# Optimization experiments

Hardware: AMD Instinct MI355X
Metric: run time of the kernel (lower is better)

The kernel has to match this reference:

```python
"""Two layers of a parallel-branch hybrid decoder trunk (Griffin-style gated merge).

Per layer (pre-RMSNorm, plain residual adds):
  h = RMSNorm(x)
  one combined input projection of h whose columns are partitioned into
    [MLA q-compression | MLA kv-compression + decoupled rope key |
     SWA-GQA q | SWA-GQA k | SWA-GQA v | memory cross-attn q | 3 branch gates]
  branch A: multi-head latent attention (DeepSeek-V3), causal, decoupled rotary key
  branch B: sliding-window (128) GQA with learned per-head sinks (gpt-oss), banded
            blocks, T5 relative-position bias (table shared by both layers)
  branch C: cross-attention (4 heads) into 256 memory tokens
  y = sum_b sigmoid(gate_b(h)) * (o_b @ W_o_b);  x += y @ W_out
  x += SquaredReLU-MLP(RMSNorm(x))
Final RMSNorm.

Inputs: x (BATCH, SEQ, D_MODEL) f32, mem (BATCH, 256, D_MODEL) f32, parameters.
Output: (BATCH, SEQ, D_MODEL).
"""
import math
import jax, jax.numpy as jnp
from jax import lax

D_MODEL = 1024
BATCH = 1
SEQ = 16384
DEPTH = 2

MLA_HEADS = 8
MLA_Q_LORA = 256
MLA_KV_LORA = 128
MLA_NOPE = 64
MLA_ROPE = 32
MLA_V = 64
Q_BLOCK = 128
ROPE_THETA = 10000.0
SWA_HEADS = 8
SWA_KV_HEADS = 2
SWA_HD = 64
WINDOW = 128
BLOCK = 128
REL_BUCKETS = 32
REL_MAX_DIST = 128
MEM_LEN = 256
MEM_HEADS = 4
MEM_HD = 128
N_BRANCH = 3
D_FF = 4 * D_MODEL
EPS = 1e-6

IN_SIZES = (
    MLA_Q_LORA,
    MLA_KV_LORA + MLA_ROPE,
    SWA_HEADS * SWA_HD,
    SWA_KV_HEADS * SWA_HD,
    SWA_KV_HEADS * SWA_HD,
    MEM_HEADS * MEM_HD,
    N_BRANCH * D_MODEL,
)
IN_COLS = sum(IN_SIZES)


def rms_norm(x, g):
    x32 = x.astype(jnp.float32)
    y = x32 * lax.rsqrt(jnp.mean(x32 * x32, axis=-1, keepdims=True) + EPS)
    return y.astype(x.dtype) * g


def split_points():
    pts, acc = [], 0
    for s in IN_SIZES[:-1]:
        acc += s
        pts.append(acc)
    return pts


def rope_tables(seq):
    pos = jnp.arange(seq, dtype=jnp.float32)
    inv = 1.0 / (ROPE_THETA ** (jnp.arange(0, MLA_ROPE, 2, dtype=jnp.float32) / MLA_ROPE))
    ang = pos[:, None] * inv[None, :]
    return jnp.cos(ang), jnp.sin(ang)


def apply_rope(t, cos, sin):
    cos = cos.astype(t.dtype)
    sin = sin.astype(t.dtype)
    t1, t2 = jnp.split(t, 2, axis=-1)
    return jnp.concatenate([t1 * cos - t2 * sin, t2 * cos + t1 * sin], axis=-1)


def t5_bucket(dist):
    """Causal (unidirectional) T5 bucket of non-negative distance q-k."""
    n = jnp.maximum(dist, 0)
    max_exact = REL_BUCKETS // 2
    nf = jnp.maximum(n, 1).astype(jnp.float32)
    large = max_exact + (jnp.log(nf / max_exact) / math.log(REL_MAX_DIST / max_exact)
                         * (REL_BUCKETS - max_exact)).astype(jnp.int32)
    large = jnp.minimum(large, REL_BUCKETS - 1)
    return jnp.where(n < max_exact, n, large)


def mla_attention(q_nope, q_rope, k_nope, k_rope, v):
    """Causal MLA over 128-query blocks.
    q_nope (B,S,H,NOPE), q_rope (B,S,H,ROPE), k_nope (B,S,H,NOPE), k_rope (B,S,ROPE) shared,
    v (B,S,H,V) -> (B,S,H*V)."""
    B, S = q_nope.shape[0], q_nope.shape[1]
    nb = S // Q_BLOCK
    scale = (MLA_NOPE + MLA_ROPE) ** -0.5
    k_pos = jnp.arange(S)

    def to_blocks(t):
        return jnp.moveaxis(t.reshape(B, nb, Q_BLOCK, *t.shape[2:]), 1, 0)

    def one_block(args):
        qn, qr, i = args
        s = (jnp.einsum('bqhd,bkhd->bhqk', qn, k_nope)
             + jnp.einsum('bqhd,bkd->bhqk', qr, k_rope)).astype(jnp.float32) * scale
        q_pos = i * Q_BLOCK + jnp.arange(Q_BLOCK)
        s = jnp.where(k_pos[None, :] <= q_pos[:, None], s, -jnp.inf)
        p = jax.nn.softmax(s, axis=-1).astype(v.dtype)
        return jnp.einsum('bhqk,bkhd->bqhd', p, v)

    out = lax.map(one_block, (to_blocks(q_nope), to_blocks(q_rope), jnp.arange(nb)))
    return jnp.moveaxis(out, 0, 1).reshape(B, S, MLA_HEADS * MLA_V)


def swa_attention(q, k, v, rel_bias, sinks):
    """Sliding-window GQA with T5 bias and per-head sink logits, banded blocks.
    q (B,S,SWA_HEADS,HD), k/v (B,S,SWA_KV_HEADS,HD), rel_bias (BUCKETS,SWA_HEADS),
    sinks (SWA_HEADS,) -> (B,S,SWA_HEADS*HD)."""
    B, S = q.shape[0], q.shape[1]
    nb = S // BLOCK
    G, R = SWA_KV_HEADS, SWA_HEADS // SWA_KV_HEADS
    qb = q.reshape(B, nb, BLOCK, G, R, SWA_HD)
    kb = k.reshape(B, nb, BLOCK, G, SWA_HD)
    vb = v.reshape(B, nb, BLOCK, G, SWA_HD)

    def with_prev(t):
        prev = jnp.pad(t, ((0, 0), (1, 0), (0, 0), (0, 0), (0, 0)))[:, :-1]
        return jnp.concatenate([prev, t], axis=2)

    kk, vv = with_prev(kb), with_prev(vb)
    s = jnp.einsum('bnqgrd,bnkgd->bngrqk', qb, kk).astype(jnp.float32) * (SWA_HD ** -0.5)

    qi = jnp.arange(BLOCK)[:, None]
    kj = jnp.arange(2 * BLOCK)[None, :]
    dist = qi + BLOCK - kj
    bias = rel_bias.astype(jnp.float32)[t5_bucket(dist)]
    bias = jnp.transpose(bias, (2, 0, 1)).reshape(G, R, BLOCK, 2 * BLOCK)
    band = (dist >= 0) & (dist < WINDOW)
    has_prev = (jnp.arange(nb) > 0)[:, None, None] | (kj >= BLOCK)[None]
    valid = band[None] & has_prev
    s = jnp.where(valid[None, :, None, None], s + bias, -jnp.inf)

    sink = jnp.broadcast_to(sinks.astype(jnp.float32).reshape(1, 1, G, R, 1, 1),
                            s.shape[:-1] + (1,))
    p = jax.nn.softmax(jnp.concatenate([s, sink], axis=-1), axis=-1)[..., :-1].astype(v.dtype)
    o = jnp.einsum('bngrqk,bnkgd->bnqgrd', p, vv)
    return o.reshape(B, S, SWA_HEADS * SWA_HD)


def mem_attention(q, km, vm):
    """Cross-attention into memory tokens. q (B,S,Hm,Dm), km/vm (B,M,Hm,Dm) -> (B,S,Hm*Dm)."""
    B, S = q.shape[0], q.shape[1]
    s = jnp.einsum('bshd,bmhd->bhsm', q, km).astype(jnp.float32) * (MEM_HD ** -0.5)
    p = jax.nn.softmax(s, axis=-1).astype(vm.dtype)
    return jnp.einsum('bhsm,bmhd->bshd', p, vm).reshape(B, S, MEM_HEADS * MEM_HD)


def setup_inputs(seed: int = 0) -> dict:
    key = jax.random.key(seed)
    ks = jax.random.split(key, 24)

    def nrm(k, shape, scale):
        return jax.random.normal(k, shape, jnp.float32) * scale

    def gain(k, shape):
        return 1.0 + 0.02 * jax.random.normal(k, shape, jnp.float32)

    L, D = DEPTH, D_MODEL
    return {
        "x": nrm(ks[0], (BATCH, SEQ, D), 1.0),
        "mem": nrm(ks[1], (BATCH, MEM_LEN, D), 1.0),
        "rel_bias": nrm(ks[2], (REL_BUCKETS, SWA_HEADS), 0.5),
        "attn_norm": gain(ks[3], (L, D)),
        "mem_norm": gain(ks[4], (L, D)),
        "w_in": nrm(ks[5], (L, D, IN_COLS), D ** -0.5),
        "b_gate": nrm(ks[6], (L, N_BRANCH * D), 0.02),
        "mla_q_norm": gain(ks[7], (L, MLA_Q_LORA)),
        "w_uq": nrm(ks[8], (L, MLA_Q_LORA, MLA_HEADS * (MLA_NOPE + MLA_ROPE)), MLA_Q_LORA ** -0.5),
        "mla_kv_norm": gain(ks[9], (L, MLA_KV_LORA)),
        "w_ukv": nrm(ks[10], (L, MLA_KV_LORA, MLA_HEADS * (MLA_NOPE + MLA_V)), MLA_KV_LORA ** -0.5),
        "attn_sinks": nrm(ks[11], (L, SWA_HEADS), 0.5),
        "w_mem_kv": nrm(ks[12], (L, D, 2 * MEM_HEADS * MEM_HD), D ** -0.5),
        "w_o_mla": nrm(ks[13], (L, MLA_HEADS * MLA_V, D), (MLA_HEADS * MLA_V) ** -0.5),
        "w_o_swa": nrm(ks[14], (L, SWA_HEADS * SWA_HD, D), (SWA_HEADS * SWA_HD) ** -0.5),
        "w_o_mem": nrm(ks[15], (L, MEM_HEADS * MEM_HD, D), (MEM_HEADS * MEM_HD) ** -0.5),
        "w_out": nrm(ks[16], (L, D, D), D ** -0.5),
        "mlp_norm": gain(ks[17], (L, D)),
        "w_up": nrm(ks[18], (L, D, D_FF), D ** -0.5),
        "w_down": nrm(ks[19], (L, D_FF, D), D_FF ** -0.5),
        "final_norm": gain(ks[20], (D,)),
    }


def reference(x, mem, rel_bias, attn_norm, mem_norm, w_in, b_gate, mla_q_norm, w_uq,
              mla_kv_norm, w_ukv, attn_sinks, w_mem_kv, w_o_mla, w_o_swa, w_o_mem,
              w_out, mlp_norm, w_up, w_down, final_norm):
    B, S, D = x.shape
    cos, sin = rope_tables(S)
    pts = split_points()

    for l in range(DEPTH):
        h = rms_norm(x, attn_norm[l])
        proj = h @ w_in[l]
        c_q, kv_a, q_s, k_s, v_s, q_m, gates = jnp.split(proj, pts, axis=-1)

        c_q = rms_norm(c_q, mla_q_norm[l])
        q = (c_q @ w_uq[l]).reshape(B, S, MLA_HEADS, MLA_NOPE + MLA_ROPE)
        q_nope = q[..., :MLA_NOPE]
        q_pe = apply_rope(q[..., MLA_NOPE:], cos[:, None, :], sin[:, None, :])
        c_kv = rms_norm(kv_a[..., :MLA_KV_LORA], mla_kv_norm[l])
        k_pe = apply_rope(kv_a[..., MLA_KV_LORA:], cos, sin)
        kv = (c_kv @ w_ukv[l]).reshape(B, S, MLA_HEADS, MLA_NOPE + MLA_V)
        o_mla = mla_attention(q_nope, q_pe, kv[..., :MLA_NOPE], k_pe, kv[..., MLA_NOPE:])

        o_swa = swa_attention(q_s.reshape(B, S, SWA_HEADS, SWA_HD),
                              k_s.reshape(B, S, SWA_KV_HEADS, SWA_HD),
                              v_s.reshape(B, S, SWA_KV_HEADS, SWA_HD),
                              rel_bias, attn_sinks[l])

        mn = rms_norm(mem, mem_norm[l])
        kvm = (mn @ w_mem_kv[l]).reshape(mem.shape[0], MEM_LEN, 2, MEM_HEADS, MEM_HD)
        o_mem = mem_attention(q_m.reshape(B, S, MEM_HEADS, MEM_HD), kvm[:, :, 0], kvm[:, :, 1])

        g = jax.nn.sigmoid(gates + b_gate[l]).reshape(B, S, N_BRANCH, D)
        y = (g[..., 0, :] * (o_mla @ w_o_mla[l])
             + g[..., 1, :] * (o_swa @ w_o_swa[l])
             + g[..., 2, :] * (o_mem @ w_o_mem[l]))
        x = x + y @ w_out[l]

        h = rms_norm(x, mlp_norm[l])
        x = x + jnp.square(jax.nn.relu(h @ w_up[l])) @ w_down[l]

    return rms_norm(x, final_norm)
```

## Files before the change

### kernel.hip

```cpp
#include <hip/hip_runtime.h>
#include <hip/hip_cooperative_groups.h>
#include <cstdio>
#include <cstdint>
namespace cg = cooperative_groups;
namespace pg8 {
#define PG8_LAS __attribute__((address_space(3)))
typedef unsigned short bf16_t;
typedef short bf16x8 __attribute__((ext_vector_type(8)));
typedef float f32x4 __attribute__((ext_vector_type(4)));
typedef unsigned u32x4 __attribute__((ext_vector_type(4)));
constexpr int BM = 256, BK = 64, HALF = 128, HTB = HALF * BK * 2  , STAGE_BYTES = 8 * HTB, NXCD = 8, WGM = 8;

__host__ __device__ __forceinline__ int lds_byte(int r, int c) { const int st = (r >> 4) * 2 + (c >> 5), rr = r & 15, cc = c & 31, ob = rr * 64 + cc * 2; return st * 1024 + (ob ^ (((ob >> 9) & 1) << 5)); }
__host__ __device__ __forceinline__ void stage_rc(int b, int& R, int& C) { const int st = b / 1024, sb = b % 1024, swz = sb ^ (((sb >> 9) & 1) << 5); R = (st >> 1) * 16 + swz / 64; C = (st & 1) * 32 + (swz % 64) / 2; }
__host__ __device__ __forceinline__ int perm32(int rho) { const int n = rho >> 4, i = rho & 15; return 8 * (i >> 2) + 4 * n + (i & 3); }

struct Unit { int pm, pn; };
struct Gemm { const bf16_t* A; const bf16_t* Bt; int M, N, K; };

struct StaticOrder {
    int nM, nN, nwg, G, c;
    __host__ __device__ void init(int M, int N, int G_, int c_) { nM = M / BM; nN = N / BM; nwg = nM * nN; G = G_; c = c_; }
    __host__ __device__ bool next(int i, Unit& u) const {
        const long L = (long)i * G + c; if (L >= nwg) return false;
// ... 110 lines not shown
                    for (int n = 0; n < 2; ++n) acc[a][b][m][n] = (f32x4){0.f, 0.f, 0.f, 0.f};
        cur = nxt; cA = nA; cB = nB; ++ui;
        if constexpr (ALIGN_EPI) { if (wr == 1) PG8_BAR; }
    }
    PG8_WAIT_V(0);
    if constexpr (!ALIGN_EPI) { if (wr == 0) PG8_BAR; }
    PG8_BAR;
    if constexpr (Epi::AFTER_DRAIN) { E.fused(acc, cur, wr, wc, fr, fq, lds, wid, lane); S.done(cur); }
#undef PG8_SA
#undef PG8_SB
#undef PG8_STAGE
#undef PG8_LDA
#undef PG8_LDB
#undef PG8_MMA
#undef PG8_WAIT_V
#undef PG8_WAIT_L
#undef PG8_BAR
#undef PG8_SCHED
}
}

typedef unsigned short bf16_t;
typedef short bf16x8 __attribute__((ext_vector_type(8)));
typedef float f32x4 __attribute__((ext_vector_type(4)));
typedef float f32x2 __attribute__((ext_vector_type(2)));
typedef float f32x16 __attribute__((ext_vector_type(16)));
typedef unsigned u32x4 __attribute__((ext_vector_type(4)));
typedef unsigned u32x2 __attribute__((ext_vector_type(2)));
typedef __bf16 bf16x2_t __attribute__((ext_vector_type(2)));
#define LAS __attribute__((address_space(3)))
#define GAS __attribute__((address_space(1)))

constexpr int S = 16384, D = 1024, DFF = 4096, NL = 2, MEML = 256;
constexpr int INCOLS = 4768;
constexpr float EPS = 1e-6f;
constexpr float LOG2E = 1.4426950408889634f;
constexpr float QS_SCALE = 0.125f * LOG2E;
constexpr float QM_SCALE = 0.08838834764831845f * LOG2E;
constexpr float QMLA_SCALE = 0.10206207261596575f * LOG2E;

constexpr size_t W_IN = 0;
constexpr size_t W_G = W_IN + (size_t)1792 * 1024;
constexpr size_t W_UQ = W_G + (size_t)3072 * 1024;
constexpr size_t W_UKV = W_UQ + (size_t)768 * 256;
constexpr size_t W_MEM = W_UKV + (size_t)1024 * 128;
constexpr size_t W_O = W_MEM + (size_t)1024 * 1024;
constexpr size_t W_OUT = W_O + (size_t)3 * 1024 * 512;
constexpr size_t W_UP = W_OUT + (size_t)1024 * 1024;
constexpr size_t W_DOWN = W_UP + (size_t)4096 * 1024;
constexpr size_t W_LAYER_ELEMS = W_DOWN + (size_t)1024 * 4096;
constexpr size_t MiB = 1u << 20;
constexpr size_t W_LAYER_BYTES = 34 * MiB;
static_assert(W_LAYER_ELEMS * 2 <= W_LAYER_BYTES, "weights");
constexpr size_t WS_W = 0;
constexpr size_t WS_XB = 68 * MiB;
constexpr size_t WS_SMALL = 100 * MiB;
constexpr size_t WS_RS = WS_SMALL;
constexpr size_t WS_RSTDM = WS_RS + 9 * (size_t)S * 4;
constexpr size_t WS_BIAS = WS_RSTDM + 1024;
constexpr size_t WS_ROPE = WS_BIAS + 4096;
constexpr size_t WS_MEMB = WS_ROPE + (size_t)S * 16 * 8;
constexpr size_t WS_KMEM = WS_MEMB + (size_t)256 * 1024 * 2;
constexpr size_t WS_VMEM = WS_KMEM + (size_t)256 * 512 * 2;
constexpr size_t WS_PTAB = WS_VMEM + (size_t)256 * 512 * 2;
constexpr size_t WS_BG = WS_PTAB + 64;
constexpr size_t WS_SINK = WS_BG + 2 * 3072 * 4;
constexpr size_t WS_FN = WS_SINK + 64;
constexpr size_t WS_BAR = WS_FN + 4096;
static_assert(WS_BAR + 16384 <= 104 * MiB, "small region");
constexpr size_t WS_H = 104 * MiB;
constexpr size_t WS_QMLA = 104 * MiB;
constexpr size_t WS_KMLA = 128 * MiB;
constexpr size_t WS_VMLA = 152 * MiB;
constexpr size_t WS_QS = 168 * MiB;
constexpr size_t WS_KS = 184 * MiB;
constexpr size_t WS_VS = 188 * MiB;
constexpr size_t WS_QM = 192 * MiB;
constexpr size_t WS_CQ = 208 * MiB;
constexpr size_t WS_CKV = 216 * MiB;
constexpr size_t WS_OMLA = 220 * MiB;
constexpr size_t WS_T = 104 * MiB;
constexpr size_t WS_YB = 136 * MiB;
static_assert(WS_OMLA + (size_t)S * 512 * 2 <= 256 * MiB, "ws");

struct Args {
    const float* in[21];
    float* out; unsigned char* ws;
};
enum { I_X = 0, I_MEM, I_RELB, I_ATTN_NORM, I_MEM_NORM, I_W_IN, I_B_GATE, I_QNORM, I_W_UQ, I_KVNORM, I_W_UKV, I_SINKS, I_W_MEMKV, I_WO_MLA, I_WO_SWA, I_WO_MEM, I_W_OUT, I_MLP_NORM, I_W_UP, I_W_DOWN, I_FNORM };

__device__ __forceinline__ unsigned cvtpk(float lo, float hi) { f32x2 v = {lo, hi}; bf16x2_t b = __builtin_convertvector(v, bf16x2_t); return __builtin_bit_cast(unsigned, b); }
__device__ __forceinline__ float bf_lo(unsigned u) { return __uint_as_float(u << 16); }
__device__ __forceinline__ float bf_hi(unsigned u) { return __uint_as_float(u & 0xffff0000u); }
__device__ __forceinline__ float wave_sum(float v) {
#pragma unroll
    for (int o = 1; o < 64; o <<= 1) v += __shfl_xor(v, o);
    return v;
}

enum { M_WIN = 0, M_MEM, M_UQ, M_UKV, M_GATE, M_Z, M_RES, M_UP };
struct Epi {
    static constexpr bool PERM = true, AFTER_DRAIN = false;
    int mode, br, layer; unsigned char* ws;
    __device__ __forceinline__ void store8(GAS bf16_t* dst, const f32x4& a, const f32x4& b) const {
        u32x4 w; w.x = cvtpk(a[0], a[1]); w.y = cvtpk(a[2], a[3]); w.z = cvtpk(b[0], b[1]); w.w = cvtpk(b[2], b[3]);
        *(GAS u32x4*)dst = w;
    }
    __device__ __forceinline__ float sq8(const f32x4& a0, const f32x4& a1) const { return (a0[0]*a0[0] + a0[1]*a0[1]) + (a0[2]*a0[2] + a0[3]*a0[3]) + (a1[0]*a1[0] + a1[1]*a1[1]) + (a1[2]*a1[2] + a1[3]*a1[3]); }
    __device__ __forceinline__ void operator()(const f32x4 (&acc)[2][2][4][2], const pg8::Unit& u, int wr, int wc, int fr_in, int fq_in) const {
        int fr = fr_in, fq = fq_in; asm volatile("" : "+v"(fr), "+v"(fq));
        const int pn = u.pn;
        GAS unsigned char* wsg = (GAS unsigned char*)ws;
        GAS float* RS = (GAS float*)(wsg + WS_RS);
        const GAS float* rs_in = RS + (size_t)(4 * layer) * S; float inv_k = 1.0f / 1024.0f;
        if (mode == M_MEM) rs_in = (const GAS float*)(wsg + WS_RSTDM);
        if (mode == M_UQ) { rs_in = RS + (size_t)(4 * layer + 1) * S; inv_k = 1.0f / 256.0f; }
        if (mode == M_UKV) { rs_in = RS + (size_t)(4 * layer + 2) * S; inv_k = 1.0f / 128.0f; }
        if (mode == M_UP) rs_in = RS + (size_t)(4 * layer + 3) * S;
        GAS float* rs_out = RS + (size_t)(4 * layer + 1) * S;
        if (mode == M_WIN && pn == 1) rs_out = RS + (size_t)(4 * layer + 2) * S;
        if (mode == M_RES) rs_out = RS + (size_t)(4 * layer + 3 + br) * S;
        const GAS float* resid = nullptr; GAS float* X = nullptr;
        if (mode == M_RES) { X = (GAS float*)*(float* const GAS*)(wsg + WS_PTAB + 8); resid = (layer == 0 && br == 0) ? (const GAS float*)*(const float* const GAS*)(wsg + WS_PTAB) : X; }
#pragma unroll
        for (int ai = 0; ai < 2; ++ai)
#pragma unroll
            for (int m = 0; m < 4; ++m) {
                const int row = u.pm * 256 + ai * 128 + wr * 64 + m * 16 + fr;
                float sc = 1.f;
                if (mode == M_MEM) sc = rs_in[row];
                else if (mode != M_Z && mode != M_RES) sc = __builtin_amdgcn_rsqf(rs_in[row] * inv_k + EPS);
                if (mode == M_UQ) sc *= QMLA_SCALE;
                float ss = 0.f;
#pragma unroll
                for (int bj = 0; bj < 2; ++bj) {
                    const int ct = bj * 128 + wc * 32 + 8 * fq;
                    f32x4 a0 = acc[ai][bj][m][0] * sc, a1 = acc[ai][bj][m][1] * sc;
                    switch (mode) {
                    case M_WIN: {
                        if (pn == 0) { store8((GAS bf16_t*)(wsg + WS_CQ) + (size_t)row * 256 + ct, a0, a1); ss += sq8(a0, a1); }
                        else if (pn == 1) {
                            if (bj == 0) { store8((GAS bf16_t*)(wsg + WS_CKV) + (size_t)row * 128 + ct, a0, a1); ss += sq8(a0, a1); }
                            else if (wc == 0) {
                                const GAS f32x2* cs = (const GAS f32x2*)(wsg + WS_ROPE) + (size_t)row * 16 + 4 * fq;
                                f32x4 o1, o2;
#pragma unroll
                                for (int e = 0; e < 4; ++e) { const f32x2 c = cs[e]; o1[e] = a0[e] * c.x - a1[e] * c.y; o2[e] = a1[e] * c.x + a0[e] * c.y; }
                                u32x2 w1, w2; w1.x = cvtpk(o1[0], o1[1]); w1.y = cvtpk(o1[2], o1[3]); w2.x = cvtpk(o2[0], o2[1]); w2.y = cvtpk(o2[2], o2[3]);
                                GAS bf16_t* kr = (GAS bf16_t*)(wsg + WS_KMLA) + (size_t)row * 768 + 64 + 4 * fq;
#pragma unroll
                                for (int hh = 0; hh < 8; ++hh) { *(GAS u32x2*)(kr + hh * 96) = w1; *(GAS u32x2*)(kr + hh * 96 + 16) = w2; }
                            }
                        }
                        else if (pn < 4) { store8((GAS bf16_t*)(wsg + WS_QS) + (size_t)row * 512 + (pn - 2) * 256 + ct, a0 * QS_SCALE, a1 * QS_SCALE); }
                        else if (pn == 4) { if (bj == 0) store8((GAS bf16_t*)(wsg + WS_KS) + (size_t)row * 128 + ct, a0, a1); else store8((GAS bf16_t*)(wsg + WS_VS) + (size_t)row * 128 + ct - 128, a0, a1); }
                        else { store8((GAS bf16_t*)(wsg + WS_QM) + (size_t)row * 512 + (pn - 5) * 256 + ct, a0 * QM_SCALE, a1 * QM_SCALE); }
                    } break;
                    case M_MEM: {
                        if (pn < 2) store8((GAS bf16_t*)(wsg + WS_KMEM) + (size_t)row * 512 + pn * 256 + ct, a0, a1);
                        else store8((GAS bf16_t*)(wsg + WS_VMEM) + (size_t)row * 512 + (pn - 2) * 256 + ct, a0, a1);
                    } break;
                    case M_UQ: {
                        if (pn < 2) { const int c = pn * 256 + ct; store8((GAS bf16_t*)(wsg + WS_QMLA) + (size_t)row * 768 + (c >> 6) * 96 + (c & 63), a0, a1); }
                        else {
                            const int head = 4 * bj + wc;
                            const GAS f32x2* cs = (const GAS f32x2*)(wsg + WS_ROPE) + (size_t)row * 16 + 4 * fq;
                            f32x4 o1, o2;
#pragma unroll
                            for (int e = 0; e < 4; ++e) { const f32x2 c = cs[e]; o1[e] = a0[e] * c.x - a1[e] * c.y; o2[e] = a1[e] * c.x + a0[e] * c.y; }
                            u32x2 w1, w2; w1.x = cvtpk(o1[0], o1[1]); w1.y = cvtpk(o1[2], o1[3]); w2.x = cvtpk(o2[0], o2[1]); w2.y = cvtpk(o2[2], o2[3]);
                            GAS bf16_t* qrp = (GAS bf16_t*)(wsg + WS_QMLA) + (size_t)row * 768 + head * 96 + 64 + 4 * fq;
                            *(GAS u32x2*)qrp = w1; *(GAS u32x2*)(qrp + 16) = w2;
                        }
                    } break;
                    case M_UKV: {
                        if (pn < 2) { const int c = pn * 256 + ct; store8((GAS bf16_t*)(wsg + WS_KMLA) + (size_t)row * 768 + (c >> 6) * 96 + (c & 63), a0, a1); }
                        else {
                            GAS unsigned short* vt = (GAS unsigned short*)(wsg + WS_VMLA) + (size_t)((pn - 2) * 256 + ct) * S + row;
                            const unsigned w0 = cvtpk(a0[0], a0[1]), w1 = cvtpk(a0[2], a0[3]), w2 = cvtpk(a1[0], a1[1]), w3 = cvtpk(a1[2], a1[3]);
                            vt[0 * (size_t)S] = (unsigned short)(w0 & 0xffffu); vt[1 * (size_t)S] = (unsigned short)(w0 >> 16);
                            vt[2 * (size_t)S] = (unsigned short)(w1 & 0xffffu); vt[3 * (size_t)S] = (unsigned short)(w1 >> 16);
                            vt[4 * (size_t)S] = (unsigned short)(w2 & 0xffffu); vt[5 * (size_t)S] = (unsigned short)(w2 >> 16);
                            vt[6 * (size_t)S] = (unsigned short)(w3 & 0xffffu); vt[7 * (size_t)S] = (unsigned short)(w3 >> 16);
                        }
                    } break;
                    case M_GATE: {
                        const int c = pn * 256 + ct;
                        const GAS float* bg = (const GAS float*)(wsg + WS_BG) + layer * 3072 + br * 1024 + c;
                        const f32x4 b0 = *(const GAS f32x4*)bg, b1 = *(const GAS f32x4*)(bg + 4);
                        f32x4 g0, g1;
#pragma unroll
                        for (int e = 0; e < 4; ++e) { g0[e] = __builtin_amdgcn_rcpf(1.f + __builtin_amdgcn_exp2f(-(a0[e] + b0[e]) * LOG2E)); g1[e] = __builtin_amdgcn_rcpf(1.f + __builtin_amdgcn_exp2f(-(a1[e] + b1[e]) * LOG2E)); }
                        store8((GAS bf16_t*)(wsg + WS_T) + (size_t)row * 1024 + c, g0, g1);
                    } break;
                    case M_Z: {
                        const int c = pn * 256 + ct;
                        const u32x4 t = *(const GAS u32x4*)((GAS bf16_t*)(wsg + WS_T) + (size_t)row * 1024 + c);
                        GAS bf16_t* yp = (GAS bf16_t*)(wsg + WS_YB) + (size_t)row * 1024 + c;
                        f32x4 y0 = {0.f, 0.f, 0.f, 0.f}, y1 = {0.f, 0.f, 0.f, 0.f};
                        if (br > 0) { const u32x4 yo = *(const GAS u32x4*)yp;
                            y0 = (f32x4){bf_lo(yo.x), bf_hi(yo.x), bf_lo(yo.y), bf_hi(yo.y)}; y1 = (f32x4){bf_lo(yo.z), bf_hi(yo.z), bf_lo(yo.w), bf_hi(yo.w)}; }
                        y0 += a0 * (f32x4){bf_lo(t.x), bf_hi(t.x), bf_lo(t.y), bf_hi(t.y)};
                        y1 += a1 * (f32x4){bf_lo(t.z), bf_hi(t.z), bf_lo(t.w), bf_hi(t.w)};
                        store8(yp, y0, y1);
                    } break;
                    case M_RES: {
                        const int c = pn * 256 + ct;
                        const f32x4 x0 = *(const GAS f32x4*)(resid + (size_t)row * 1024 + c) + a0, x1 = *(const GAS f32x4*)(resid + (size_t)row * 1024 + c + 4) + a1;
                        *(GAS f32x4*)(X + (size_t)row * 1024 + c) = x0; *(GAS f32x4*)(X + (size_t)row * 1024 + c + 4) = x1;
                        store8((GAS bf16_t*)(wsg + WS_XB) + (size_t)row * 1024 + c, x0, x1);
                        ss += sq8(x0, x1);
                    } break;
                    default: {
                        f32x4 r0, r1;
#pragma unroll
                        for (int e = 0; e < 4; ++e) { const float v0 = fmaxf(a0[e], 0.f), v1 = fmaxf(a1[e], 0.f); r0[e] = v0 * v0; r1[e] = v1 * v1; }
                        store8((GAS bf16_t*)(wsg + WS_H) + (size_t)row * 4096 + pn * 256 + ct, r0, r1);
                    } break;
                    }
                }
                if (mode == M_RES || (mode == M_WIN && pn < 2)) {
                    ss += __shfl_xor(ss, 16); ss += __shfl_xor(ss, 32);
                    if (fq == 0) __hip_atomic_fetch_add(rs_out + row, ss, __ATOMIC_RELAXED, __HIP_MEMORY_SCOPE_AGENT);
                }
            }
    }
};

__device__ __forceinline__ int crow(int i, int h) { return (i & 3) + 8 * (i >> 2) + 4 * h; }
#define MFMA32(a, b, c) __builtin_amdgcn_mfma_f32_32x32x16_bf16((a), (b), (c), 0, 0, 0)

template <int DQK, int DV, int MODE>
__device__ __forceinline__ void attn_unit(LAS unsigned char* lds, const GAS bf16_t* Q, int qpitch, const GAS bf16_t* K, int kpitch, const GAS bf16_t* V, int vpitch,
                                          GAS bf16_t* O, int opitch, int q0, int t_begin, int t_end, const GAS float* biasrow, float sink_l2, int tid) {
    constexpr int KSTR = (DQK + 8) * 2, VSTR = 144, KBUF = 64 * KSTR, VBUF = DV * VSTR;
    constexpr int NKC = DQK / 8, NKCH = 64 * NKC, KIT = (NKCH + 511) / 512, VIT = DV / 64, NC = DQK / 16, NDB = DV / 32;
    constexpr int OFF_K = 0, OFF_V = 2 * KBUF, OFF_BIAS = 2 * KBUF + 2 * VBUF;
    static_assert(OFF_BIAS + 512 <= 131072, "attention lds");
    const int lane = tid & 63, w = __builtin_amdgcn_readfirstlane(tid >> 6), r = lane & 31, h = lane >> 5;
    const int R0 = q0 + 32 * w;
    LAS float* biasl = (LAS float*)(lds + OFF_BIAS);
    if (MODE == 1) { if (tid < 128) biasl[tid] = biasrow[tid]; }
    bf16x8 qr[NC];
#pragma unroll
    for (int c = 0; c < NC; ++c) qr[c] = *(const GAS bf16x8*)(Q + (size_t)(R0 + r) * qpitch + 16 * c + 8 * h);
    u32x4 kst[KIT], vst[VIT];
    const int vpos = (lane & ~15) | (((lane >> 2) & 1) << 3) | (((lane >> 3) & 1) << 2) | (lane & 3);
#define ATT_LOAD(t) do { \
        _Pragma("unroll") for (int i_ = 0; i_ < KIT; ++i_) { const int c_ = tid + 512 * i_; if (c_ < NKCH) { const int row_ = c_ / NKC, col_ = c_ % NKC; \
            kst[i_] = *(const GAS u32x4*)(K + (size_t)(64 * (t) + row_) * kpitch + col_ * 8); } } \
        _Pragma("unroll") for (int i_ = 0; i_ < VIT; ++i_) vst[i_] = *(const GAS u32x4*)(V + (size_t)(64 * (t) + lane) * vpitch + (w + 8 * i_) * 8); } while (0)
#define ATT_STORE(buf) do { \
        _Pragma("unroll") for (int i_ = 0; i_ < KIT; ++i_) { const int c_ = tid + 512 * i_; if (c_ < NKCH) { const int row_ = c_ / NKC, col_ = c_ % NKC; \
            *(LAS u32x4*)(lds + OFF_K + (buf) * KBUF + row_ * KSTR + col_ * 16) = kst[i_]; } } \
        _Pragma("unroll") for (int i_ = 0; i_ < VIT; ++i_) { LAS unsigned short* vd_ = (LAS unsigned short*)(lds + OFF_V + (buf) * VBUF + ((w + 8 * i_) * 8) * VSTR + vpos * 2); \
            const u32x4 v_ = vst[i_]; \
            vd_[0 * (VSTR / 2)] = (unsigned short)(v_.x & 0xffffu); vd_[1 * (VSTR / 2)] = (unsigned short)(v_.x >> 16); \
            vd_[2 * (VSTR / 2)] = (unsigned short)(v_.y & 0xffffu); vd_[3 * (VSTR / 2)] = (unsigned short)(v_.y >> 16); \
            vd_[4 * (VSTR / 2)] = (unsigned short)(v_.z & 0xffffu); vd_[5 * (VSTR / 2)] = (unsigned short)(v_.z >> 16); \
            vd_[6 * (VSTR / 2)] = (unsigned short)(v_.w & 0xffffu); vd_[7 * (VSTR / 2)] = (unsigned short)(v_.w >> 16); } } while (0)

    float mrun = (MODE == 1) ? sink_l2 : -INFINITY;
    float lrun = (MODE == 1 && h == 0) ? 1.f : 0.f;
    f32x16 o[NDB];
#pragma unroll
    for (int db = 0; db < NDB; ++db)
#pragma unroll
        for (int i = 0; i < 16; ++i) o[db][i] = 0.f;

    ATT_LOAD(t_begin);
    ATT_STORE(0);
    __syncthreads();
    for (int t = t_begin; t < t_end; ++t) {
        const int buf = (t - t_begin) & 1;
        const bool more = (t + 1 < t_end);
        if (more) ATT_LOAD(t + 1);
        bool skip = false;
        if (MODE == 0) skip = (64 * t > R0 + 31);
        if (MODE == 1) skip = (64 * t > R0 + 31) || (64 * t + 63 < R0 - 127);
        if (!skip) {
            f32x16 p0, p1;
#pragma unroll
            for (int i = 0; i < 16; ++i) { p0[i] = 0.f; p1[i] = 0.f; }
            const LAS unsigned char* kp = lds + OFF_K + buf * KBUF + r * KSTR + h * 16;
#pragma unroll
            for (int c = 0; c < NC; ++c) {
                const bf16x8 k0 = *(const LAS bf16x8*)(kp + c * 32);
                const bf16x8 k1 = *(const LAS bf16x8*)(kp + 32 * KSTR + c * 32);
                p0 = MFMA32(k0, qr[c], p0); p1 = MFMA32(k1, qr[c], p1);
            }
            const int qa = R0 + r;
            if (MODE == 0) {
                if (64 * t + 63 > R0) {
#pragma unroll
                    for (int i = 0; i < 16; ++i) { const int kv = 64 * t + crow(i, h); if (kv > qa) p0[i] = -INFINITY; if (kv + 32 > qa) p1[i] = -INFINITY; }
                }
            }
            if (MODE == 1) {
#pragma unroll
                for (int i = 0; i < 16; ++i) { const int d0 = qa - (64 * t + crow(i, h)), d1 = d0 - 32;
                    const float b0 = biasl[d0 & 127], b1 = biasl[d1 & 127];
                    p0[i] = (d0 >= 0 && d0 < 128) ? p0[i] + b0 : -INFINITY; p1[i] = (d1 >= 0 && d1 < 128) ? p1[i] + b1 : -INFINITY; }
            }
            float mx = fmaxf(p0[0], p1[0]);
#pragma unroll
            for (int i = 1; i < 16; ++i) mx = fmaxf(mx, fmaxf(p0[i], p1[i]));
// ... 300 lines not shown
    return r;
}

#define XB_TMO      128
#define XB_XCNT(j)  (256  + 64 * (j))
#define XB_XSUB(j)  (1280 + 64 * (j))
#define XB_XGEN(j)  (2304 + 64 * (j))
#define XB_TOP      3328
#define XB_TOPGEN   3392
#define XCD_BAR_WORDS 3456
#define XB_SPIN_CAP (1u << 18)

__device__ __forceinline__ unsigned xb_ld(unsigned* p)              { return __hip_atomic_load(p, __ATOMIC_RELAXED, __HIP_MEMORY_SCOPE_AGENT); }
__device__ __forceinline__ unsigned xb_add(unsigned* p, unsigned v) { return __hip_atomic_fetch_add(p, v, __ATOMIC_RELAXED, __HIP_MEMORY_SCOPE_AGENT); }
__device__ __forceinline__ unsigned xb_xcc_id() { return (unsigned)__builtin_amdgcn_s_getreg((3 << 11) | 20) & 0xFu; }
#define XB_SPIN(cond, bar) do { unsigned _sp = 0; while (cond) { __builtin_amdgcn_s_sleep(1); \
    if ((++_sp & 255u) == 0u) { if (xb_ld(&(bar)[XB_TMO])) break; if (_sp > XB_SPIN_CAP) { atomicAdd(&(bar)[XB_TMO], 1u); break; } } } } while (0)

struct XcdBarrier {
    unsigned* bar; unsigned x;
    volatile LAS unsigned* st;
};

__device__ __forceinline__ XcdBarrier xcd_barrier_post(unsigned* bar, volatile LAS unsigned* st) {
    XcdBarrier b; b.bar = bar; b.x = xb_xcc_id(); b.st = st;
    if (threadIdx.x == 0) (void)xb_add(&bar[XB_XCNT(b.x)], 1u);
    return b;
}
__device__ __forceinline__ void xcd_barrier_complete(unsigned* bar, unsigned x, unsigned& nloc, unsigned& nx) {
    const unsigned G = gridDim.x * gridDim.y * gridDim.z;
    unsigned sum, cnt, mine, sp = 0u;
    for (;;) {
        sum = 0u; cnt = 0u; mine = 0u;
#pragma unroll
        for (unsigned j = 0; j < 16; ++j) { const unsigned c = xb_ld(&bar[XB_XCNT(j)]); sum += c; cnt += (c > 0u) ? 1u : 0u; mine = (j == x) ? c : mine; }
        if (sum == G) break;
        __builtin_amdgcn_s_sleep(1);
        if ((++sp & 255u) == 0u) { if (xb_ld(&bar[XB_TMO])) break; if (sp > XB_SPIN_CAP) { atomicAdd(&bar[XB_TMO], 1u); break; } }
    }
    nloc = mine > 0u ? mine : 1u; nx = cnt > 0u ? cnt : 1u;
}

__device__ __forceinline__ void xcd_barrier(const XcdBarrier& b) {
    asm volatile("s_waitcnt vmcnt(0)" ::: "memory");
    __syncthreads();
    if (threadIdx.x == 0) {
        unsigned* bar = b.bar;
        __builtin_amdgcn_s_waitcnt(0);
        unsigned nloc = b.st[0], nx = b.st[1];
        if (nloc == 0u) { xcd_barrier_complete(bar, b.x, nloc, nx); b.st[0] = nloc; b.st[1] = nx; }
        const unsigned old = xb_add(&bar[XB_XSUB(b.x)], 1u);
        const unsigned gen = old / nloc;
        if (old + 1u == (gen + 1u) * nloc) {
            __builtin_amdgcn_fence(__ATOMIC_RELEASE, "agent");
            asm volatile("s_waitcnt vmcnt(0)" ::: "memory");
            const unsigned og = xb_add(&bar[XB_TOP], 1u);
            const unsigned tg = og / nx;
            if (og + 1u == (tg + 1u) * nx) xb_add(&bar[XB_TOPGEN], 1u);
            else XB_SPIN(xb_ld(&bar[XB_TOPGEN]) == tg, bar);
            __builtin_amdgcn_fence(__ATOMIC_ACQUIRE, "agent");
            xb_add(&bar[XB_XGEN(b.x)], 1u);
            asm volatile("s_waitcnt vmcnt(0)" ::: "memory");
        } else {
            XB_SPIN(xb_ld(&bar[XB_XGEN(b.x)]) == gen, bar);
            __builtin_amdgcn_fence(__ATOMIC_ACQUIRE, "agent");
            asm volatile("s_waitcnt vmcnt(0)" ::: "memory");
        }
    }
    __syncthreads();
}

constexpr int LDS_BYTES = 147456;
__global__ void __launch_bounds__(512, 2) fwd_mega(Args a) {
    extern __shared__ __attribute__((aligned(16))) unsigned char lds_raw[];
    LAS unsigned char* lds = (LAS unsigned char*)lds_raw;
    cg::grid_group grid = cg::this_grid();
    const int tid = threadIdx.x, lane = tid & 63, wave = __builtin_amdgcn_readfirstlane(tid >> 6);
    const int G = gridDim.x, bid = blockIdx.x;
    unsigned char* ws_k = a.ws;

    {
        unsigned char* ws = ws_k;
        bf16_t* XB = (bf16_t*)(ws + WS_XB);
        float* RS = (float*)(ws + WS_RS);
        LAS float* scr = (LAS float*)(lds + wave * 16896);
        const int gw = bid * 8 + wave, ngw = G * 8;
        constexpr int IT_WG = 448, IT_UQ = 1216, IT_UKV = 1264, IT_MEM = 1296, IT_O0 = 1552, IT_O1 = 1680, IT_O2 = 1808, IT_OUT = 1936, IT_UP = 2192, IT_DOWN = 3216, IT_LAYER = 4240;
        for (int itg = gw; itg < NL * IT_LAYER; itg += ngw) {
            const int l = itg / IT_LAYER, r = itg % IT_LAYER;
            bf16_t* WL = (bf16_t*)(ws + WS_W + (size_t)l * W_LAYER_BYTES);
            const float* Wp; const float* gp = nullptr; bf16_t* Dp; int Kk, Ns, Nd, kind = 0, off = 0, it;
            if (r < IT_WG)        { it = r;           Wp = a.in[I_W_IN] + (size_t)l * D * INCOLS; Kk = D; Ns = INCOLS; gp = a.in[I_ATTN_NORM] + l * D; Dp = WL + W_IN; Nd = 1792; kind = 1; }
            else if (r < IT_UQ)   { it = r - IT_WG;   Wp = a.in[I_W_IN] + (size_t)l * D * INCOLS; Kk = D; Ns = INCOLS; gp = a.in[I_ATTN_NORM] + l * D; Dp = WL + W_G; Nd = 3072; off = 1696; }
            else if (r < IT_UKV)  { it = r - IT_UQ;   Wp = a.in[I_W_UQ] + (size_t)l * 256 * 768; Kk = 256; Ns = 768; gp = a.in[I_QNORM] + l * 256; Dp = WL + W_UQ; Nd = 768; kind = 2; }
            else if (r < IT_MEM)  { it = r - IT_UKV;  Wp = a.in[I_W_UKV] + (size_t)l * 128 * 1024; Kk = 128; Ns = 1024; gp = a.in[I_KVNORM] + l * 128; Dp = WL + W_UKV; Nd = 1024; kind = 3; }
            else if (r < IT_O0)   { it = r - IT_MEM;  Wp = a.in[I_W_MEMKV] + (size_t)l * D * 1024; Kk = D; Ns = 1024; gp = a.in[I_MEM_NORM] + l * D; Dp = WL + W_MEM; Nd = 1024; }
            else if (r < IT_O1)   { it = r - IT_O0;   Wp = a.in[I_WO_MLA] + (size_t)l * 512 * D; Kk = 512; Ns = D; Dp = WL + W_O; Nd = 1024; }
            else if (r < IT_O2)   { it = r - IT_O1;   Wp = a.in[I_WO_SWA] + (size_t)l * 512 * D; Kk = 512; Ns = D; Dp = WL + W_O + (size_t)1024 * 512; Nd = 1024; }
            else if (r < IT_OUT)  { it = r - IT_O2;   Wp = a.in[I_WO_MEM] + (size_t)l * 512 * D; Kk = 512; Ns = D; Dp = WL + W_O + (size_t)2 * 1024 * 512; Nd = 1024; }
            else if (r < IT_UP)   { it = r - IT_OUT;  Wp = a.in[I_W_OUT] + (size_t)l * D * D; Kk = D; Ns = D; Dp = WL + W_OUT; Nd = 1024; }
            else if (r < IT_DOWN) { it = r - IT_UP;   Wp = a.in[I_W_UP] + (size_t)l * D * DFF; Kk = D; Ns = DFF; gp = a.in[I_MLP_NORM] + l * D; Dp = WL + W_UP; Nd = 4096; }
            else                  { it = r - IT_DOWN; Wp = a.in[I_W_DOWN] + (size_t)l * DFF * D; Kk = DFF; Ns = D; Dp = WL + W_DOWN; Nd = 1024; }
            conv_item(Wp, Kk, Ns, gp, Dp, Nd, kind, off, scr, it, lane);
        }
        for (int m = gw; m < S; m += ngw) { const float ss = row_to_bf16(a.in[I_X] + (size_t)m * D, XB + (size_t)m * D, lane); if (lane == 0) RS[m] = ss; }
        { bf16_t* MEMB = (bf16_t*)(ws + WS_MEMB); float* RSTDM = (float*)(ws + WS_RSTDM);
          for (int m = gw; m < MEML; m += ngw) { const float ss = row_to_bf16(a.in[I_MEM] + (size_t)m * D, MEMB + (size_t)m * D, lane); if (lane == 0) RSTDM[m] = 1.0f / sqrtf(ss * (1.0f / D) + EPS); } }
        const int gt = bid * 512 + tid, ngt = G * 512;
        for (int i = gt; i < 8 * S; i += ngt) RS[S + i] = 0.f;
        { f32x2* ROPE = (f32x2*)(ws + WS_ROPE);
          for (int i = gt; i < S * 16; i += ngt) {
            const int pos = i >> 4, fi = i & 15;
            const float ang = (float)pos * rope_inv(fi);
            const double rev = (double)ang * 0.15915494309189535;
            const float fr = (float)(rev - __builtin_rint(rev));
            f32x2 cs; cs.x = __builtin_amdgcn_cosf(fr); cs.y = __builtin_amdgcn_sinf(fr);
            ROPE[i] = cs;
          } }
        { float* BIAS = (float*)(ws + WS_BIAS);
          for (int i = gt; i < 8 * 128; i += ngt) {
            const int hh = i >> 7, n = i & 127;
            int bucket = n;
            if (n >= 16) { const float lg = __builtin_amdgcn_logf((float)n * 0.0625f) * (16.0f / 3.0f); bucket = 16 + (int)lg; if (bucket > 31) bucket = 31; }
            BIAS[i] = a.in[I_RELB][bucket * 8 + hh] * LOG2E;
          } }
        { float* BG = (float*)(ws + WS_BG); float* SK = (float*)(ws + WS_SINK); float* FN = (float*)(ws + WS_FN);
          for (int i = gt; i < 2 * 3072; i += ngt) BG[i] = a.in[I_B_GATE][i];
          for (int i = gt; i < 16; i += ngt) SK[i] = a.in[I_SINKS][i] * LOG2E;
          for (int i = gt; i < 1024; i += ngt) FN[i] = a.in[I_FNORM][i];
          for (int i = gt; i < 4096; i += ngt) ((unsigned*)(ws + WS_BAR))[i] = 0u;
          if (gt == 0) { unsigned long long* pt = (unsigned long long*)(ws + WS_PTAB); pt[0] = (unsigned long long)(uintptr_t)a.in[I_X]; pt[1] = (unsigned long long)(uintptr_t)a.out; } }
    }
    if (tid < 2) ((volatile LAS unsigned*)(lds + 143360))[tid] = 0u;
    grid.sync();
    const XcdBarrier xbar = xcd_barrier_post((unsigned*)(ws_k + WS_BAR), (volatile LAS unsigned*)(lds + 143360));

    constexpr int NSTEPS = 14 * NL;
    for (int step = 0; step < NSTEPS; ++step) {
        bool do_sync = true;
        const int l = step / 14, k = step % 14;
        unsigned char* ws = ws_k; asm volatile("" : "+s"(ws));
        if (k == 4) {
            int tidv = threadIdx.x; asm volatile("" : "+v"(tidv));
            GAS unsigned char* wsg = (GAS unsigned char*)ws;
            GAS bf16_t* QMLA = (GAS bf16_t*)(wsg + WS_QMLA); GAS bf16_t* KMLA = (GAS bf16_t*)(wsg + WS_KMLA); GAS bf16_t* VMLA = (GAS bf16_t*)(wsg + WS_VMLA); GAS bf16_t* OMLA = (GAS bf16_t*)(wsg + WS_OMLA);
            for (int u = bid; u < 256; u += G) {
                const int hh = u & 7, j = u >> 3;
                for (int kk = 0; kk < 2; ++kk) {
                    const int qb = kk == 0 ? 63 - j : j;
                    attn_unit_pipe<96, 0, true>(lds, QMLA + hh * 96, 768, KMLA + hh * 96, 768, VMLA + (size_t)(hh * 64) * S, S, OMLA + hh * 64, 512, 256 * qb, 0, 4 * (qb + 1), nullptr, 0.f, tidv);
                }
            }
            tidv = threadIdx.x; asm volatile("" : "+v"(tidv));
            GAS bf16_t* QS = (GAS bf16_t*)(wsg + WS_QS); GAS bf16_t* KS = (GAS bf16_t*)(wsg + WS_KS); GAS bf16_t* VS = (GAS bf16_t*)(wsg + WS_VS);
            const GAS float* BIAS = (const GAS float*)(wsg + WS_BIAS); const GAS float* SK = (const GAS float*)(wsg + WS_SINK);
            for (int u = bid; u < 512; u += G) {
                const int hh = u >> 6, qb = u & 63, g = hh >> 2;
                const int tb = 4 * qb - 2 < 0 ? 0 : 4 * qb - 2;
                attn_unit<64, 64, 1>(lds, QS + hh * 64, 512, KS + g * 64, 128, VS + g * 64, 128, QS + hh * 64, 512, 256 * qb, tb, 4 * qb + 4, BIAS + hh * 128, SK[l * 8 + hh], tidv);
            }
            tidv = threadIdx.x; asm volatile("" : "+v"(tidv));
            GAS bf16_t* QM = (GAS bf16_t*)(wsg + WS_QM); GAS bf16_t* KMEM = (GAS bf16_t*)(wsg + WS_KMEM); GAS bf16_t* VMEM = (GAS bf16_t*)(wsg + WS_VMEM);
            for (int u = bid; u < 256; u += G) {
                const int hh = u >> 6, qb = u & 63;
                attn_unit<128, 128, 2>(lds, QM + hh * 128, 512, KMEM + hh * 128, 512, VMEM + hh * 128, 512, QM + hh * 128, 512, 256 * qb, 0, 4, nullptr, 0.f, tidv);
            }
        } else {
            const bf16_t* WL = (const bf16_t*)(ws + WS_W + (size_t)l * W_LAYER_BYTES);
            const bf16_t* XB = (const bf16_t*)(ws + WS_XB);
            pg8::Gemm g{}; Epi E{}; int cid = bid;
            E.ws = ws; E.layer = l;
            switch (k) {
            case 0: g = pg8::Gemm{XB, WL + W_IN, S, 1792, 1024}; E.mode = M_WIN; do_sync = false; break;
            case 1: g = pg8::Gemm{(const bf16_t*)(ws + WS_MEMB), WL + W_MEM, MEML, 1024, 1024}; E.mode = M_MEM; cid = G - 1 - bid; break;
            case 2: g = pg8::Gemm{(const bf16_t*)(ws + WS_CQ), WL + W_UQ, S, 768, 256}; E.mode = M_UQ; do_sync = false; break;
            case 3: g = pg8::Gemm{(const bf16_t*)(ws + WS_CKV), WL + W_UKV, S, 1024, 128}; E.mode = M_UKV; cid = G - 1 - bid; break;
            case 5: case 7: case 9: { const int br = (k - 5) >> 1; g = pg8::Gemm{XB, WL + W_G + (size_t)br * 1024 * 1024, S, 1024, 1024}; E.mode = M_GATE; E.br = br; do_sync = false; } break;
            case 6: case 8: case 10: { const int br = (k - 6) >> 1; const bf16_t* Ab = (const bf16_t*)(ws + (br == 0 ? WS_OMLA : (br == 1 ? WS_QS : WS_QM)));
                    g = pg8::Gemm{Ab, WL + W_O + (size_t)br * 1024 * 512, S, 1024, 512}; E.mode = M_Z; E.br = br; do_sync = (k == 10); } break;
            case 11: g = pg8::Gemm{(const bf16_t*)(ws + WS_YB), WL + W_OUT, S, 1024, 1024}; E.mode = M_RES; E.br = 0; break;
            case 12: g = pg8::Gemm{XB, WL + W_UP, S, 4096, 1024}; E.mode = M_UP; break;
            default: g = pg8::Gemm{(const bf16_t*)(ws + WS_H), WL + W_DOWN, S, 1024, 4096}; E.mode = M_RES; E.br = 1; break;
            }
            pg8::StaticOrder SO; SO.init(g.M, g.N, G, cid);
            pg8::gemm_phase<Epi, pg8::StaticOrder, true, true>(lds, g, SO, E);
        }
        if (do_sync) xcd_barrier(xbar);
    }
    {
        unsigned char* ws = ws_k;
        int tidf = threadIdx.x; asm volatile("" : "+v"(tidf));
        const int lane = tidf & 63, wave = __builtin_amdgcn_readfirstlane(tidf >> 6);
        const int gw = bid * 8 + wave, ngw = G * 8;
        float* X = *(float* const*)(ws + WS_PTAB + 8);
        const float* rsf = (const float*)(ws + WS_RS) + (size_t)(4 * NL) * S;
        const f32x4* gn = (const f32x4*)(ws + WS_FN) + lane;
        for (int m = gw; m < S; m += ngw) {
            f32x4* xr = (f32x4*)(X + (size_t)m * D) + lane;
            const float rstd = 1.0f / sqrtf(rsf[m] * (1.0f / D) + EPS);
#pragma unroll
            for (int j = 0; j < 4; ++j) { f32x4 v = xr[64 * j]; v = v * rstd * gn[64 * j]; xr[64 * j] = v; }
        }
    }
}

extern "C" void kernel_launch(void* const* d_in, const int* in_sizes, int n_in, void* d_out, int out_size, void* d_ws, size_t ws_size, hipStream_t stream) {
    static int grid = 0;
    if (grid == 0) {
        int dev = 0, cus = 0, per_cu = 0;
        (void)hipGetDevice(&dev);
        (void)hipDeviceGetAttribute(&cus, hipDeviceAttributeMultiprocessorCount, dev);
        (void)hipFuncSetAttribute((const void*)fwd_mega, hipFuncAttributeMaxDynamicSharedMemorySize, LDS_BYTES);
        (void)hipOccupancyMaxActiveBlocksPerMultiprocessor(&per_cu, (const void*)fwd_mega, 512, LDS_BYTES);
        if (per_cu < 1) per_cu = 1;
        grid = cus * per_cu;
        if (grid <= 0) grid = 256;
    }
    Args a{};
    for (int i = 0; i < 21; ++i) a.in[i] = (const float*)d_in[i];
    a.out = (float*)d_out; a.ws = (unsigned char*)d_ws;
    void* args[] = {&a};
    hipError_t e = hipLaunchCooperativeKernel((void*)fwd_mega, dim3(grid), dim3(512), args, LDS_BYTES, stream);
    if (e != hipSuccess) fprintf(stderr, "cooperative launch failed: %s (grid %d)\n", hipGetErrorString(e), grid);
}
```

Baseline: 2.324 ms.

## Drop f32 residual stream and replace row-sum atomics with partial-sum slots

The residual epilogue now reads the previous residual from the bf16 copy instead of an f32 buffer and no longer writes the f32 residual. The final norm reconstructs x from bf16. Per-row sum-of-squares atomics are replaced by plain stores into 16 partial slots per row, which consumers add up, and the zeroing pass for those sums is removed. This trades f32 residual precision, since errors can accumulate across layers, for less HBM traffic and no atomic contention.

Result: no change. 2.297 ms (-1.2%).

```diff
diff --git a/kernel.hip b/kernel.hip
--- a/kernel.hip
+++ b/kernel.hip
@@ -216,6 +216,8 @@
 constexpr size_t WS_T = 104 * MiB;
 constexpr size_t WS_YB = 136 * MiB;
 static_assert(WS_OMLA + (size_t)S * 512 * 2 <= 256 * MiB, "ws");
+constexpr size_t WS_RSP = 236 * MiB;
+static_assert(WS_RSP + 9 * (size_t)S * 16 * 4 <= 256 * MiB, "ws");
 
 struct Args {
     const float* in[21];
@@ -245,17 +247,17 @@
         int fr = fr_in, fq = fq_in; asm volatile("" : "+v"(fr), "+v"(fq));
         const int pn = u.pn;
         GAS unsigned char* wsg = (GAS unsigned char*)ws;
-        GAS float* RS = (GAS float*)(wsg + WS_RS);
-        const GAS float* rs_in = RS + (size_t)(4 * layer) * S; float inv_k = 1.0f / 1024.0f;
+        GAS float* RS = (GAS float*)(wsg + WS_RSP);
+        const GAS float* rs_in = RS + (size_t)(4 * layer) * S * 16; float inv_k = 1.0f / 1024.0f; int nq = 4;
         if (mode == M_MEM) rs_in = (const GAS float*)(wsg + WS_RSTDM);
-        if (mode == M_UQ) { rs_in = RS + (size_t)(4 * layer + 1) * S; inv_k = 1.0f / 256.0f; }
-        if (mode == M_UKV) { rs_in = RS + (size_t)(4 * layer + 2) * S; inv_k = 1.0f / 128.0f; }
-        if (mode == M_UP) rs_in = RS + (size_t)(4 * layer + 3) * S;
-        GAS float* rs_out = RS + (size_t)(4 * layer + 1) * S;
-        if (mode == M_WIN && pn == 1) rs_out = RS + (size_t)(4 * layer + 2) * S;
-        if (mode == M_RES) rs_out = RS + (size_t)(4 * layer + 3 + br) * S;
+        if (mode == M_UQ) { rs_in = RS + (size_t)(4 * layer + 1) * S * 16; inv_k = 1.0f / 256.0f; nq = 1; }
+        if (mode == M_UKV) { rs_in = RS + (size_t)(4 * layer + 2) * S * 16; inv_k = 1.0f / 128.0f; nq = 1; }
+        if (mode == M_UP) rs_in = RS + (size_t)(4 * layer + 3) * S * 16;
+        GAS float* rs_out = RS + (size_t)(4 * layer + 1) * S * 16 + wc;
+        if (mode == M_WIN && pn == 1) rs_out = RS + (size_t)(4 * layer + 2) * S * 16 + wc;
+        if (mode == M_RES) rs_out = RS + (size_t)(4 * layer + 3 + br) * S * 16 + pn * 4 + wc;
         const GAS float* resid = nullptr; GAS float* X = nullptr;
-        if (mode == M_RES) { X = (GAS float*)*(float* const GAS*)(wsg + WS_PTAB + 8); resid = (layer == 0 && br == 0) ? (const GAS float*)*(const float* const GAS*)(wsg + WS_PTAB) : X; }
+        if (mode == M_RES && layer == 0 && br == 0) resid = (const GAS float*)*(const float* const GAS*)(wsg + WS_PTAB);
 #pragma unroll
         for (int ai = 0; ai < 2; ++ai)
 #pragma unroll
@@ -263,7 +265,12 @@
                 const int row = u.pm * 256 + ai * 128 + wr * 64 + m * 16 + fr;
                 float sc = 1.f;
                 if (mode == M_MEM) sc = rs_in[row];
-                else if (mode != M_Z && mode != M_RES) sc = __builtin_amdgcn_rsqf(rs_in[row] * inv_k + EPS);
+                else if (mode != M_Z && mode != M_RES) {
+                    const GAS f32x4* pp = (const GAS f32x4*)(rs_in + (size_t)row * 16);
+                    f32x4 p = pp[0]; float rs = (p[0] + p[1]) + (p[2] + p[3]);
+                    if (nq == 4) { p = pp[1]; rs += (p[0] + p[1]) + (p[2] + p[3]); p = pp[2]; rs += (p[0] + p[1]) + (p[2] + p[3]); p = pp[3]; rs += (p[0] + p[1]) + (p[2] + p[3]); }
+                    sc = __builtin_amdgcn_rsqf(rs * inv_k + EPS);
+                }
                 if (mode == M_UQ) sc *= QMLA_SCALE;
                 float ss = 0.f;
 #pragma unroll
@@ -340,9 +347,12 @@
                     } break;
                     case M_RES: {
                         const int c = pn * 256 + ct;
-                        const f32x4 x0 = *(const GAS f32x4*)(resid + (size_t)row * 1024 + c) + a0, x1 = *(const GAS f32x4*)(resid + (size_t)row * 1024 + c + 4) + a1;
-                        *(GAS f32x4*)(X + (size_t)row * 1024 + c) = x0; *(GAS f32x4*)(X + (size_t)row * 1024 + c + 4) = x1;
-                        store8((GAS bf16_t*)(wsg + WS_XB) + (size_t)row * 1024 + c, x0, x1);
+                        GAS bf16_t* xbp = (GAS bf16_t*)(wsg + WS_XB) + (size_t)row * 1024 + c;
+                        f32x4 x0, x1;
+                        if (resid) { x0 = *(const GAS f32x4*)(resid + (size_t)row * 1024 + c); x1 = *(const GAS f32x4*)(resid + (size_t)row * 1024 + c + 4); }
+                        else { const u32x4 xo = *(const GAS u32x4*)xbp; x0 = (f32x4){bf_lo(xo.x), bf_hi(xo.x), bf_lo(xo.y), bf_hi(xo.y)}; x1 = (f32x4){bf_lo(xo.z), bf_hi(xo.z), bf_lo(xo.w), bf_hi(xo.w)}; }
+                        x0 += a0; x1 += a1;
+                        store8(xbp, x0, x1);
                         ss += sq8(x0, x1);
                     } break;
                     default: {
@@ -355,7 +365,7 @@
                 }
                 if (mode == M_RES || (mode == M_WIN && pn < 2)) {
                     ss += __shfl_xor(ss, 16); ss += __shfl_xor(ss, 32);
-                    if (fq == 0) __hip_atomic_fetch_add(rs_out + row, ss, __ATOMIC_RELAXED, __HIP_MEMORY_SCOPE_AGENT);
+                    if (fq == 0) rs_out[(size_t)row * 16] = ss;
                 }
             }
     }
@@ -822,7 +832,7 @@
     {
         unsigned char* ws = ws_k;
         bf16_t* XB = (bf16_t*)(ws + WS_XB);
-        float* RS = (float*)(ws + WS_RS);
+        float* RS = (float*)(ws + WS_RSP);
         LAS float* scr = (LAS float*)(lds + wave * 16896);
         const int gw = bid * 8 + wave, ngw = G * 8;
         constexpr int IT_WG = 448, IT_UQ = 1216, IT_UKV = 1264, IT_MEM = 1296, IT_O0 = 1552, IT_O1 = 1680, IT_O2 = 1808, IT_OUT = 1936, IT_UP = 2192, IT_DOWN = 3216, IT_LAYER = 4240;
@@ -843,11 +853,10 @@
             else                  { it = r - IT_DOWN; Wp = a.in[I_W_DOWN] + (size_t)l * DFF * D; Kk = DFF; Ns = D; Dp = WL + W_DOWN; Nd = 1024; }
             conv_item(Wp, Kk, Ns, gp, Dp, Nd, kind, off, scr, it, lane);
         }
-        for (int m = gw; m < S; m += ngw) { const float ss = row_to_bf16(a.in[I_X] + (size_t)m * D, XB + (size_t)m * D, lane); if (lane == 0) RS[m] = ss; }
+        for (int m = gw; m < S; m += ngw) { const float ss = row_to_bf16(a.in[I_X] + (size_t)m * D, XB + (size_t)m * D, lane); if (lane < 16) RS[(size_t)m * 16 + lane] = (lane == 0) ? ss : 0.f; }
         { bf16_t* MEMB = (bf16_t*)(ws + WS_MEMB); float* RSTDM = (float*)(ws + WS_RSTDM);
           for (int m = gw; m < MEML; m += ngw) { const float ss = row_to_bf16(a.in[I_MEM] + (size_t)m * D, MEMB + (size_t)m * D, lane); if (lane == 0) RSTDM[m] = 1.0f / sqrtf(ss * (1.0f / D) + EPS); } }
         const int gt = bid * 512 + tid, ngt = G * 512;
-        for (int i = gt; i < 8 * S; i += ngt) RS[S + i] = 0.f;
         { f32x2* ROPE = (f32x2*)(ws + WS_ROPE);
           for (int i = gt; i < S * 16; i += ngt) {
             const int pos = i >> 4, fi = i & 15;
@@ -933,13 +942,18 @@
         const int lane = tidf & 63, wave = __builtin_amdgcn_readfirstlane(tidf >> 6);
         const int gw = bid * 8 + wave, ngw = G * 8;
         float* X = *(float* const*)(ws + WS_PTAB + 8);
-        const float* rsf = (const float*)(ws + WS_RS) + (size_t)(4 * NL) * S;
+        const float* rsf = (const float*)(ws + WS_RSP) + (size_t)(4 * NL) * S * 16;
         const f32x4* gn = (const f32x4*)(ws + WS_FN) + lane;
+        const bf16_t* XBf = (const bf16_t*)(ws + WS_XB);
         for (int m = gw; m < S; m += ngw) {
             f32x4* xr = (f32x4*)(X + (size_t)m * D) + lane;
-            const float rstd = 1.0f / sqrtf(rsf[m] * (1.0f / D) + EPS);
-#pragma unroll
-            for (int j = 0; j < 4; ++j) { f32x4 v = xr[64 * j]; v = v * rstd * gn[64 * j]; xr[64 * j] = v; }
+            const u32x2* xb = (const u32x2*)(XBf + (size_t)m * D) + lane;
+            float rsum = 0.f;
+#pragma unroll
+            for (int k4 = 0; k4 < 4; ++k4) { const f32x4 p = *(const f32x4*)(rsf + (size_t)m * 16 + 4 * k4); rsum += (p[0] + p[1]) + (p[2] + p[3]); }
+            const float rstd = 1.0f / sqrtf(rsum * (1.0f / D) + EPS);
+#pragma unroll
+            for (int j = 0; j < 4; ++j) { const u32x2 p = xb[64 * j]; f32x4 v = {bf_lo(p.x), bf_hi(p.x), bf_lo(p.y), bf_hi(p.y)}; v = v * rstd * gn[64 * j]; xr[64 * j] = v; }
         }
     }
 }
```
